# Kernel tuning notes

Hardware: AMD Instinct MI355X
Metric: run time of the kernel (lower is better)

Reference implementation:

```python
import jax, jax.numpy as jnp
from jax import lax
import numpy as np

D_MODEL = 2048
BATCH = 2
SEQ = 4096
DEPTH = 2

GRID_W = 64
CTX_LEN = 256
BRANCH = 1024
N_BRANCH = 3
EPS = 1e-6

RW_HEADS = 16
RW_HD = 64
RW_LORA = 64
RW_GN_EPS = 64e-5
RW_SHIFT = 3 * BRANCH + 4 * RW_LORA

AT_HEADS = 8
AT_KV = 2
AT_HD = 128
Q_BLOCK = 128
ROPE_THETA = 10000.0

ML_HEADS = 4
ML_DK = 128
ML_DV = 256
ML_CHUNK = 128
GATE_CAP = 15.0

IN_SIZES = (RW_SHIFT, BRANCH,
            AT_HEADS * AT_HD, AT_KV * AT_HD, AT_KV * AT_HD, BRANCH,
            ML_HEADS * ML_DK, ML_HEADS * ML_DK, ML_HEADS * ML_DV, BRANCH, 4 * ML_HEADS, BRANCH,
            N_BRANCH * D_MODEL)
D_IN = sum(IN_SIZES)


def rms_norm(x, g):
    xf = x.astype(jnp.float32)
    y = xf * lax.rsqrt(jnp.mean(xf * xf, axis=-1, keepdims=True) + EPS)
    return (y * g.astype(jnp.float32)).astype(x.dtype)


def segment_neighbours(u, n_ctx):
    L = u.shape[1]
    pos = jnp.arange(L)
    zero = jnp.zeros((), u.dtype)
    prev = jnp.pad(u[:, :-1], ((0, 0), (1, 0), (0, 0)))
    nxt = jnp.pad(u[:, 1:], ((0, 0), (0, 1), (0, 0)))
    prev = jnp.where((pos == n_ctx)[None, :, None], zero, prev)
    nxt = jnp.where((pos == n_ctx - 1)[None, :, None], zero, nxt)
    return prev, nxt


def axial_rope(x, cos, sin):
    shp = x.shape
    q = AT_HD // 4
    xs = x.reshape(*shp[:-1], 2, 2, q)
    x1, x2 = xs[..., 0, :], xs[..., 1, :]
    expand = (1,) * (x.ndim - 3)
    c = cos.reshape(cos.shape[0], *expand, 2, q).astype(x.dtype)
    s = sin.reshape(sin.shape[0], *expand, 2, q).astype(x.dtype)
    return jnp.stack([x1 * c - x2 * s, x1 * s + x2 * c], axis=-2).reshape(shp)


def rwkv7_scan(r, w, a, b, k, v):
    Bsz, L, H, N = r.shape

    def step(S, inp):
        r_t, w_t, a_t, b_t, k_t, v_t = inp
        sa = jnp.einsum('bhvk,bhk->bhv', S, a_t)
        S = S * w_t[:, :, None, :] + sa[..., None] * b_t[:, :, None, :] + v_t[..., None] * k_t[:, :, None, :]
        return S, jnp.einsum('bhvk,bhk->bhv', S, r_t)

    S0 = jnp.zeros((Bsz, H, N, N), jnp.float32)
    xs = tuple(jnp.swapaxes(t, 0, 1) for t in (r, w, a, b, k, v))
    _, y = lax.scan(step, S0, xs)
    return jnp.swapaxes(y, 0, 1)


def rwkv7_branch(xr, xk, xv, xwd, xad, w_up, w0, a_up, a0, k_k, k_a, r_k, ln_w, ln_b, bwd):
    f32 = jnp.float32
    Bsz, L, _ = xr.shape
    heads = lambda t: t.astype(f32).reshape(Bsz, L, RW_HEADS, RW_HD)
    r, k, v = heads(xr), heads(xk), heads(xv)
    kk = k * k_k.astype(f32).reshape(RW_HEADS, RW_HD)
    kk = kk / jnp.maximum(jnp.linalg.norm(kk, axis=-1, keepdims=True), 1e-12)
    k_a = k_a.astype(f32).reshape(RW_HEADS, RW_HD)
    outs = []
    for d, order in ((0, None), (1, bwd)):
        wd = xwd[..., d * RW_LORA:(d + 1) * RW_LORA].astype(f32)
        ad = xad[..., d * RW_LORA:(d + 1) * RW_LORA].astype(f32)
        w_log = -jax.nn.softplus(-(w0[d].astype(f32) + jnp.tanh(wd) @ w_up[d].astype(f32))) - 0.5
        decay = heads(jnp.exp(-jnp.exp(w_log)))
        a = heads(jax.nn.sigmoid(a0[d].astype(f32) + ad @ a_up[d].astype(f32)))
        kd = k * (1.0 + (a - 1.0) * k_a)
        seqs = (r, decay, -kk, kk * a, kd, v)
        if order is not None:
            seqs = tuple(jnp.take(t, order, axis=1) for t in seqs)
        y_d = rwkv7_scan(*seqs)
        if order is not None:
            y_d = jnp.take(y_d, order, axis=1)
        outs.append(y_d)
    y = outs[0] + outs[1]
    mu = jnp.mean(y, axis=-1, keepdims=True)
    var = jnp.mean(jnp.square(y - mu), axis=-1, keepdims=True)
    y = (y - mu) * lax.rsqrt(var + RW_GN_EPS) * ln_w.astype(f32).reshape(RW_HEADS, RW_HD) \
        + ln_b.astype(f32).reshape(RW_HEADS, RW_HD)
    bonus = jnp.sum(r * k * r_k.astype(f32), axis=-1, keepdims=True) * v
    return (y + bonus).reshape(Bsz, L, BRANCH)


def gqa_branch(q, k, v, q_g, k_g, cos, sin, n_ctx):
    Bsz, L, _ = q.shape
    grp = AT_HEADS // AT_KV
    q = rms_norm(q.reshape(Bsz, L, AT_KV, grp, AT_HD), q_g)
    k = rms_norm(k.reshape(Bsz, L, AT_KV, AT_HD), k_g)
    v = v.reshape(Bsz, L, AT_KV, AT_HD)
    q = axial_rope(q, cos, sin) * (AT_HD ** -0.5)
    k = axial_rope(k, cos, sin)

    def attend(qb, keys, vals):
        s = jnp.einsum('bqgrd,bkgd->bgrqk', qb, keys).astype(jnp.float32)
        p = jax.nn.softmax(s, axis=-1).astype(vals.dtype)
        return jnp.einsum('bgrqk,bkgd->bqgrd', p, vals)

    out_c = attend(q[:, :n_ctx], k[:, :n_ctx], v[:, :n_ctx]).reshape(Bsz, n_ctx, BRANCH)
    n_lat = L - n_ctx
    nb = n_lat // Q_BLOCK
    ql = q[:, n_ctx:].reshape(Bsz, nb, Q_BLOCK, AT_KV, grp, AT_HD)
    ql = jnp.moveaxis(ql, 1, 0)
    out_l = lax.map(lambda blk: attend(blk, k, v), ql)
    out_l = jnp.moveaxis(out_l, 0, 1).reshape(Bsz, n_lat, BRANCH)
    return jnp.concatenate([out_c, out_l], axis=1)


def mlstm_chunk_scan(q, k, v, logi, logf):
    Bsz, H, L, _ = q.shape
    nc = L // ML_CHUNK
    chunks = lambda t: jnp.moveaxis(t.reshape(Bsz, H, nc, ML_CHUNK, *t.shape[3:]), 2, 0)
    tri = jnp.tril(jnp.ones((ML_CHUNK, ML_CHUNK), bool))

    def step(carry, inp):
        C, n, m = carry
        qc, kc, vc, li, lf = inp
        b = jnp.cumsum(lf, axis=-1)
        g = b[..., -1]
        dmat = jnp.where(tri, b[..., :, None] - b[..., None, :] + li[..., None, :], -jnp.inf)
        m_inter = b + m[..., None]
        m_t = jnp.maximum(m_inter, jnp.max(dmat, axis=-1))
        w_inter = jnp.exp(m_inter - m_t)
        s = jnp.einsum('bhtd,bhsd->bhts', qc, kc) * jnp.exp(dmat - m_t[..., None])
        num = w_inter[..., None] * jnp.einsum('bhtd,bhdv->bhtv', qc, C) + jnp.einsum('bhts,bhsv->bhtv', s, vc)
        den = w_inter * jnp.einsum('bhtd,bhd->bht', qc, n) + jnp.sum(s, axis=-1)
        h = num / jnp.maximum(jnp.abs(den), jnp.exp(-m_t))[..., None]
        loga = g[..., None] - b + li
        m_new = jnp.maximum(g + m, jnp.max(loga, axis=-1))
        carry_scale = jnp.exp(g + m - m_new)
        wa = jnp.exp(loga - m_new[..., None])
        C = carry_scale[..., None, None] * C + jnp.einsum('bhs,bhsd,bhsv->bhdv', wa, kc, vc)
        n = carry_scale[..., None] * n + jnp.einsum('bhs,bhsd->bhd', wa, kc)
        return (C, n, m_new), h

    init = (jnp.zeros((Bsz, H, ML_DK, ML_DV), jnp.float32),
            jnp.zeros((Bsz, H, ML_DK), jnp.float32),
            jnp.zeros((Bsz, H), jnp.float32))
    _, h = lax.scan(step, init, tuple(chunks(t) for t in (q, k, v, logi, logf)))
    return jnp.moveaxis(h, 0, 2).reshape(Bsz, H, L, ML_DV)


def mlstm_branch(q, k, v, o, gate_pre, gate_b, norm_g, bwd):
    f32 = jnp.float32
    Bsz, L, _ = q.shape
    to_heads = lambda t, dh: jnp.swapaxes(t.astype(f32).reshape(Bsz, L, ML_HEADS, dh), 1, 2)
    q = to_heads(q, ML_DK) * (ML_DK ** -0.5)
    k = to_heads(k, ML_DK)
    v = to_heads(v, ML_DV)
    pre = gate_pre.astype(f32).reshape(Bsz, L, 4, ML_HEADS) + gate_b.astype(f32)
    pre = GATE_CAP * jnp.tanh(pre / GATE_CAP)
    pre = jnp.transpose(pre, (0, 2, 3, 1))
    logi = pre[:, 0:2]
    logf = jax.nn.log_sigmoid(pre[:, 2:4])
    h_f = mlstm_chunk_scan(q, k, v, logi[:, 0], logf[:, 0])
    flip = lambda t: jnp.take(t, bwd, axis=2)
    h_b = flip(mlstm_chunk_scan(flip(q), flip(k), flip(v), flip(logi[:, 1]), flip(logf[:, 1])))
    h = jnp.swapaxes(h_f + h_b, 1, 2)
    h = rms_norm(h, norm_g.reshape(ML_HEADS, ML_DV)).reshape(Bsz, L, BRANCH)
    return jax.nn.sigmoid(o.astype(f32)) * h


def hybrid_layer(z, mod_c, mod_l, norm_g, w_in, shift_mu, rw_w_up, rw_w0, rw_a_up, rw_a0,
                 rw_k_k, rw_k_a, rw_r_k, rw_ln_w, rw_ln_b, at_q_g, at_k_g, ml_gate_b, ml_norm_g,
                 w_branch, w_out, cos, sin, bwd, n_ctx):
    Bsz, L, _ = z.shape
    sh_c, sc_c, gt_c = jnp.split(mod_c, 3, axis=-1)
    sh_l, sc_l, gt_l = jnp.split(mod_l, 3, axis=-1)
    z_c, z_l = z[:, :n_ctx], z[:, n_ctx:]
    h = jnp.concatenate([rms_norm(z_c, norm_g) * (1 + sc_c) + sh_c,
                         rms_norm(z_l, norm_g) * (1 + sc_l[:, None]) + sh_l[:, None]], axis=1)
    proj = h @ w_in
    split_idx = tuple(int(i) for i in np.cumsum(IN_SIZES)[:-1])
    (rw_s, rw_g, at_q, at_k, at_v, at_g, ml_q, ml_k, ml_v, ml_o, ml_if, ml_g, merge) = \
        jnp.split(proj, split_idx, axis=-1)

    prev, nxt = segment_neighbours(rw_s, n_ctx)
    rw_s = rw_s + shift_mu[0] * (prev - rw_s) + shift_mu[1] * (nxt - rw_s)
    xr, xk, xv, xwd, xad = jnp.split(rw_s, (BRANCH, 2 * BRANCH, 3 * BRANCH, 3 * BRANCH + 2 * RW_LORA), axis=-1)
    y_a = rwkv7_branch(xr, xk, xv, xwd, xad, rw_w_up, rw_w0, rw_a_up, rw_a0, rw_k_k, rw_k_a,
                       rw_r_k, rw_ln_w, rw_ln_b, bwd).astype(z.dtype) * jax.nn.silu(rw_g)
    y_b = gqa_branch(at_q, at_k, at_v, at_q_g, at_k_g, cos, sin, n_ctx) * jax.nn.silu(at_g)
    y_c = mlstm_branch(ml_q, ml_k, ml_v, ml_o, ml_if, ml_gate_b, ml_norm_g, bwd).astype(z.dtype) * jax.nn.silu(ml_g)

    ys = jnp.stack([y_a, y_b, y_c], axis=2)
    branch = jnp.einsum('blnc,ncd->blnd', ys, w_branch)
    gates = jax.nn.sigmoid(merge).reshape(Bsz, L, N_BRANCH, D_MODEL)
    out = jnp.sum(gates * branch, axis=2) @ w_out
    return jnp.concatenate([z_c + gt_c * out[:, :n_ctx],
                            z_l + gt_l[:, None] * out[:, n_ctx:]], axis=1)


def setup_inputs(seed: int = 0) -> dict:
    key = jax.random.key(seed)
    ks = iter(jax.random.split(key, 40))
    f32 = jnp.float32
    nrm = lambda shape, s: jax.random.normal(next(ks), shape, f32) * s
    D = D_MODEL
    x = nrm((BATCH, SEQ, D), 1.0)
    c = nrm((BATCH, D), 1.0)
    ctx = nrm((BATCH, CTX_LEN, D), 1.0)
    c_ctx = nrm((D,), 1.0)
    norm_g = 1.0 + nrm((DEPTH, D), 0.02)
    w_ada = nrm((DEPTH, D, 3 * D), 0.5 * D ** -0.5)
# ... rest of the reference not shown
```

## Files before the change

### kernel.hip

```cpp
#include <hip/hip_runtime.h>
#include <hip/hip_cooperative_groups.h>
#include <cstdio>
#include <cstdint>

constexpr int D = 2048, BATCH = 2, SEQ = 4096, NCTX = 256, L = NCTX + SEQ, M = BATCH * L, DEPTH = 2;
constexpr int NIN = 17168, NP = 17152;
constexpr int BR = 1024;
constexpr int C_R = 0, C_K = 1024, C_V = 2048, C_WD = 3072, C_AD = 3200, C_RWG = 3328, C_ATQ = 4352, C_ATK = 5376, C_ATV = 5632,
              C_ATG = 5888, C_MLQ = 6912, C_MLK = 7424, C_MLV = 7936, C_MLO = 8960, C_MLG = 9984, C_MRG = 11008;
constexpr int GATE_COL = 9984;
constexpr int SIV = 9 * 64;
constexpr int SIR = 1408;

namespace cg = cooperative_groups;
typedef _Float16 f16;
typedef _Float16 f16x8 __attribute__((ext_vector_type(8)));
typedef _Float16 f16x4 __attribute__((ext_vector_type(4)));
typedef _Float16 f16x2 __attribute__((ext_vector_type(2)));
typedef float f32x4 __attribute__((ext_vector_type(4)));
typedef float f32x2 __attribute__((ext_vector_type(2)));
typedef unsigned u32x4 __attribute__((ext_vector_type(4)));

constexpr size_t MiB = 1u << 20;
constexpr size_t al(size_t x) { return (x + 255) / 256 * 256; }
// ... 122 lines not shown
  for (int m = gw; m < M; m += NGW) {
    const int b = m / L, t = m % L; const float* zr = zrow(a, l, m);
    const float* mv = modv + (size_t)(t < NCTX ? 2 : b) * 6144;
    f32x4 v[8]; float ss = 0.f;
#pragma unroll
    for (int j = 0; j < 8; ++j) { v[j] = *(const f32x4*)(zr + 4 * (lane + 64 * j)); ss += v[j].x * v[j].x + v[j].y * v[j].y + v[j].z * v[j].z + v[j].w * v[j].w; }
    const float rstd = rsqrtf(wave_sum(ss) * (1.f / D) + 1e-6f);
#pragma unroll
    for (int j = 0; j < 8; ++j) { const int k = 4 * (lane + 64 * j);
      const f32x4 g = *(const f32x4*)(ng + k), sh = *(const f32x4*)(mv + k), sc = *(const f32x4*)(mv + 2048 + k);
      v[j] = (v[j] * rstd * g) * (1.f + sc) + sh;
      uint2 o; o.x = pkh(v[j].x, v[j].y); o.y = pkh(v[j].z, v[j].w); *(uint2*)(H + (size_t)m * D + k) = o; }
    float gsum = 0.f;
#pragma unroll 4
    for (int g = 0; g < 16; ++g) { float p = 0.f;
#pragma unroll
      for (int j = 0; j < 8; ++j) { const f32x4 w = *(const f32x4*)(wg + g * 2048 + 4 * (lane + 64 * j)); p += v[j].x * w.x + v[j].y * w.y + v[j].z * w.z + v[j].w * w.w; }
      p = wsum_fast(p); if (lane == g) gsum = p; }
    if (lane < 16) GP[(size_t)m * 16 + lane] = gsum;
  }
}

template <class Epi>
__device__ __forceinline__ void simple_gemm(const f16* A, int lda, const f16* Bt, int ldb, int Mrows, int Ncols, int K, const Epi& epi) {
  const int tid = ltid(), lane = tid & 63, wave = tid >> 6, fr = lane & 15, fq = lane >> 4;
  const int gw = lbid() * 8 + wave, NGW = gridDim.x * 8;
  const int ntn = Ncols / 64, nun = (Mrows / 64) * ntn;
  for (int u = gw; u < nun; u += NGW) {
    const int tm = u / ntn, tn = u % ntn;
    f32x4 acc[4][4];
#pragma unroll
    for (int i = 0; i < 4; ++i)
#pragma unroll
      for (int j = 0; j < 4; ++j) acc[i][j] = (f32x4){0.f, 0.f, 0.f, 0.f};
    const f16* ap = A + (size_t)(tm * 64 + fr) * lda + fq * 8; const f16* bp = Bt + (size_t)(tn * 64 + fr) * ldb + fq * 8;
    for (int k0 = 0; k0 < K; k0 += 32) {
      f16x8 af[4], bf[4];
#pragma unroll
      for (int i = 0; i < 4; ++i) { af[i] = *(const f16x8*)(ap + (size_t)i * 16 * lda + k0); bf[i] = *(const f16x8*)(bp + (size_t)i * 16 * ldb + k0); }
#pragma unroll
      for (int i = 0; i < 4; ++i)
#pragma unroll
        for (int j = 0; j < 4; ++j) acc[i][j] = __builtin_amdgcn_mfma_f32_16x16x32_f16(af[i], bf[j], acc[i][j], 0, 0, 0);
    }
#pragma unroll
    for (int i = 0; i < 4; ++i)
#pragma unroll
      for (int j = 0; j < 4; ++j)
#pragma unroll
        for (int r = 0; r < 4; ++r) epi(tm * 64 + i * 16 + fq * 4 + r, tn * 64 + j * 16 + fr, acc[i][j][r]);
  }
}
struct EpiStoreF16 { f16* O; int ldo; __device__ __forceinline__ void operator()(int m, int n, float v) const { O[(size_t)m * ldo + n] = (f16)v; } };
struct EpiBranch { f16* O; const f16* P; int br; __device__ __forceinline__ void operator()(int m, int n, float v) const {
  const float g = sigm_f((float)P[(size_t)m * NP + C_MRG + br * D + n]); O[(size_t)m * D + n] = (f16)(g * v); } };
struct EpiOut { Args a; int l; __device__ __forceinline__ void operator()(int m, int n, float v) const {
  const int b = m / L, t = m % L; const float gt = ((const float*)(a.ws + WS_MODV))[(size_t)(l * 3 + (t < NCTX ? 2 : b)) * 6144 + 4096 + n];
  ((float*)(a.ws + WS_Z))[(size_t)m * D + n] = zrow(a, l, m)[n] + gt * v; } };


namespace pg8 {
#define PG8_LAS __attribute__((address_space(3)))
constexpr int BM = 256, BK = 64, HALF = 128, HTB = HALF * BK * 2  , STAGE_BYTES = 8 * HTB, NXCD = 8, WGM = 8;
__host__ __device__ __forceinline__ int lds_byte(int r, int c) { const int st = (r >> 4) * 2 + (c >> 5), rr = r & 15, cc = c & 31, ob = rr * 64 + cc * 2; return st * 1024 + (ob ^ (((ob >> 9) & 1) << 5)); }
__host__ __device__ __forceinline__ void stage_rc(int b, int& R, int& C) { const int st = b / 1024, sb = b % 1024, swz = sb ^ (((sb >> 9) & 1) << 5); R = (st >> 1) * 16 + swz / 64; C = (st & 1) * 32 + (swz % 64) / 2; }
__host__ __device__ __forceinline__ int perm32(int rho) { const int n = rho >> 4, i = rho & 15; return 8 * (i >> 2) + 4 * n + (i & 3); }
struct Unit { int pm, pn; };
struct Gemm { const f16* A; const f16* Bt; int lda, ldb, K, pn_grp, a_grp_cols; };
struct StaticOrder {
    int nM, nN, nwg, G, c, pn_off;
    __device__ void init(int M_, int N_, int G_, int c_, int pn_off_ = 0) { nM = M_ / BM; nN = N_ / BM; nwg = nM * nN; G = G_; c = c_; pn_off = pn_off_; }
    __device__ bool next(int i, Unit& u) const {
        const long Lx = (long)i * G + c; if (Lx >= nwg) return false;
        int wgid = (int)Lx; { const int q = nwg / NXCD, r = nwg % NXCD, xcd = wgid % NXCD, off = wgid / NXCD; wgid = (xcd < r ? xcd * (q + 1) : r * (q + 1) + (xcd - r) * q) + off; }
        const int nig = WGM * nN, gid = wgid / nig, fm = gid * WGM, gsz = (nM - fm) < WGM ? (nM - fm) : WGM;
        u.pm = fm + ((wgid % nig) % gsz); u.pn = pn_off + (wgid % nig) / gsz; return true;
    }
};
// ... 81 lines not shown
#undef PG8_LDA
#undef PG8_LDB
#undef PG8_MMA
#undef PG8_WAIT_V
#undef PG8_WAIT_L
#undef PG8_BAR
#undef PG8_SCHED
#undef PG8_UA
#undef PG8_UB
}
struct EpiP { static constexpr bool PERM = true; f16* O; int coff;
    __device__ __forceinline__ void operator()(const f32x4 (&acc)[2][2][4][2], const Unit& u, int wr, int wc, int fr, int fq) const {
        const int row0 = u.pm * BM + wr * 64 + fr, col0 = coff + u.pn * BM + wc * 32 + 8 * fq;
#pragma unroll
        for (int ai = 0; ai < 2; ++ai)
#pragma unroll
            for (int m = 0; m < 4; ++m) { f16* rowp = O + (size_t)(row0 + ai * HALF + m * 16) * NP + col0;
#pragma unroll
                for (int bj = 0; bj < 2; ++bj) { const f32x4 v0 = acc[ai][bj][m][0], v1 = acc[ai][bj][m][1];
                    u32x4 w; w.x = pkh(v0[0], v0[1]); w.y = pkh(v0[2], v0[3]); w.z = pkh(v1[0], v1[1]); w.w = pkh(v1[2], v1[3]);
                    *(u32x4*)(rowp + bj * HALF) = w; } }
    }
};
struct EpiBr { static constexpr bool PERM = true; f16* G3; f16* G3b; const f16* P;
    __device__ __forceinline__ void operator()(const f32x4 (&acc)[2][2][4][2], const Unit& u, int wr, int wc, int fr, int fq) const {
        const int row0 = u.pm * BM + wr * 64 + fr, colg = u.pn * BM + wc * 32 + 8 * fq, br = u.pn >> 3, col0 = colg - br * D;
        f16* Ob = br == 0 ? G3 : G3b + (size_t)(br - 1) * M * D;
#pragma unroll
        for (int ai = 0; ai < 2; ++ai)
#pragma unroll
            for (int m = 0; m < 4; ++m) { const int row = row0 + ai * HALF + m * 16;
#pragma unroll
                for (int bj = 0; bj < 2; ++bj) { const f32x4 v0 = acc[ai][bj][m][0], v1 = acc[ai][bj][m][1];
                    const f16x8 gp = *(const f16x8*)(P + (size_t)row * NP + C_MRG + colg + bj * HALF);
                    float gg[8];
#pragma unroll
                    for (int e = 0; e < 8; ++e) gg[e] = 1.f / (1.f + __expf(-(float)gp[e]));
                    u32x4 w; w.x = pkh(v0[0] * gg[0], v0[1] * gg[1]); w.y = pkh(v0[2] * gg[2], v0[3] * gg[3]); w.z = pkh(v1[0] * gg[4], v1[1] * gg[5]); w.w = pkh(v1[2] * gg[6], v1[3] * gg[7]);
                    *(u32x4*)(Ob + (size_t)row * D + col0 + bj * HALF) = w; } }
    }
};
struct EpiZ { static constexpr bool PERM = false; Args a; int l;
    __device__ __forceinline__ void operator()(const f32x4 (&acc)[2][2][4][2], const Unit& u, int wr, int wc, int fr, int fq) const {
        const int row0 = u.pm * BM + wr * 64 + fr, col0 = u.pn * BM + wc * 32 + 4 * fq;
        float* Z = (float*)(a.ws + WS_Z); const float* modv = (const float*)(a.ws + WS_MODV) + (size_t)l * 3 * 6144 + 4096;
#pragma unroll
        for (int ai = 0; ai < 2; ++ai)
#pragma unroll
            for (int m = 0; m < 4; ++m) { const int row = row0 + ai * HALF + m * 16; const int b = row / L, t = row % L;
                const float* zr = zrow(a, l, row); const float* gt = modv + (size_t)(t < NCTX ? 2 : b) * 6144;
#pragma unroll
                for (int bj = 0; bj < 2; ++bj)
#pragma unroll
                    for (int n = 0; n < 2; ++n) { const int c = col0 + bj * HALF + n * 16;
                        const f32x4 zo = *(const f32x4*)(zr + c), gv = *(const f32x4*)(gt + c);
                        *(f32x4*)(Z + (size_t)row * D + c) = zo + gv * acc[ai][bj][m][n]; } }
    }
};
}

__device__ __forceinline__ float shifted(const f16* P, const float* mu, int m, int col) {
// ... 104 lines not shown
  const int ax = lane >> 5, fi = lane & 31;
  if (part & 2)
  for (int m = gw; m < M; m += NGW) {
    const int t = m % L; const f16* pr = P + (size_t)m * NP;
    float x1[10], x2[10], ss[10];
#pragma unroll
    for (int hh = 0; hh < 10; ++hh) { const int src = hh < 8 ? C_ATQ + hh * 128 : C_ATK + (hh - 8) * 128; x1[hh] = (float)pr[src + ax * 64 + fi]; x2[hh] = (float)pr[src + ax * 64 + 32 + fi]; ss[hh] = x1[hh] * x1[hh] + x2[hh] * x2[hh]; }
    const f16x4 vc = *(const f16x4*)(pr + C_ATV + 4 * lane);
#pragma unroll
    for (int hh = 0; hh < 10; ++hh) ss[hh] = wsum_fast(ss[hh]);
    f32x2 cs = {1.f, 0.f};
    if (t >= NCTX) { const int n = t - NCTX; cs = cst[(ax == 0 ? n / 64 : n % 64) * 32 + fi]; }
#pragma unroll
    for (int hh = 0; hh < 10; ++hh) { const float* g = (hh < 8 ? a.in[18] : a.in[19]) + l * 128; const float rstd = rsqrtf(ss[hh] * (1.f / 128.f) + 1e-6f);
      const float y1 = x1[hh] * rstd * g[ax * 64 + fi], y2 = x2[hh] * rstd * g[ax * 64 + 32 + fi];
      f16* dst = hh < 8 ? QN + (size_t)m * 1024 + hh * 128 : KN + (size_t)m * 512 + (hh - 8) * 128;
      dst[ax * 64 + fi] = (f16)(y1 * cs.x - y2 * cs.y); dst[ax * 64 + 32 + fi] = (f16)(y1 * cs.y + y2 * cs.x); }
    *(f16x4*)(KN + (size_t)m * 512 + 256 + 4 * lane) = vc;
  }
}

__device__ __forceinline__ int scan_tok(int dir, int i) { return dir == 0 ? i : (i < NCTX ? NCTX - 1 - i : L - 1 - (i - NCTX)); }

__device__ __forceinline__ void rwkv_scan_naive(const Args& a, int u) {
  const int tid = ltid(); if (tid >= 64) return;
  const int dir = u & 1, bh = u >> 1, b = bh >> 4, h = bh & 15;
  const float* SI = (const float*)(a.ws + WS_SI) + (size_t)bh * L * SIV;
  float* Y = (float*)(a.ws + WS_YRW) + (size_t)dir * M * 1024;
  float S[64];
#pragma unroll
  for (int k = 0; k < 64; ++k) S[k] = 0.f;
  for (int i = 0; i < L; ++i) {
    const int t = scan_tok(dir, i); const float* p = SI + (size_t)t * SIV; const float* pd = p + (3 + 3 * dir) * 64;
    const float v = p[128 + tid];
    float sa = 0.f;
#pragma unroll
    for (int k = 0; k < 64; ++k) sa -= S[k] * p[64 + k];
    float y = 0.f;
#pragma unroll
    for (int k = 0; k < 64; ++k) { S[k] = S[k] * pd[k] + sa * pd[64 + k] + v * pd[128 + k]; y += S[k] * p[k]; }
    Y[((size_t)b * L + t) * 1024 + h * 64 + tid] = y;
  }
}

__device__ __forceinline__ void mlstm_naive(const Args& a, int l, int u, unsigned char* lds) {
  const int tid = ltid();
  const int dir = u & 1, bh = u >> 1, b = bh >> 2, h = bh & 3;
  const f16* P = (const f16*)(a.ws + WS_P); const float* GP = (const float*)(a.ws + WS_GPRE); const float* gb = a.in[20] + l * 16;
  float* HM = (float*)(a.ws + WS_HM) + (size_t)dir * M * 1024;
  float* qk = (float*)lds;
  float* den_s = qk + 256;
  float C[128];
#pragma unroll
  for (int d = 0; d < 128; ++d) C[d] = 0.f;
  float mrun = 0.f;
  const float bi = gb[dir * 4 + h], bf = gb[(2 + dir) * 4 + h];
  for (int i = 0; i < L; ++i) {
    const int t = scan_tok(dir, i); const size_t m = (size_t)b * L + t;
    __syncthreads();
    if (tid < 128) qk[tid] = (float)P[m * NP + C_MLQ + h * 128 + tid] * 0.08838834764831845f;
    else if (tid < 256) qk[tid] = (float)P[m * NP + C_MLK + h * 128 + (tid - 128)];
    const float pi = GP[m * 16 + dir * 4 + h] + bi, pf = GP[m * 16 + (2 + dir) * 4 + h] + bf;
    const float li = 15.f * tanhf(pi * (1.f / 15.f)), lf = -softplus_f(-15.f * tanhf(pf * (1.f / 15.f)));
    const float mnew = fmaxf(lf + mrun, li); const float fi = expf(lf + mrun - mnew), ii = expf(li - mnew); mrun = mnew;
    const float vv = tid < 256 ? (float)P[m * NP + C_MLV + h * 256 + tid] : 1.f;
    __syncthreads();
    float num = 0.f;
    if (tid <= 256) {
      const float iv = ii * vv;
#pragma unroll
      for (int d = 0; d < 128; ++d) { C[d] = fi * C[d] + iv * qk[128 + d]; num += C[d] * qk[d]; }
      if (tid == 256) den_s[0] = num;
    }
    __syncthreads();
    if (tid < 256) { const float den = den_s[0]; HM[m * 1024 + h * 256 + tid] = num / fmaxf(fabsf(den), expf(-mnew)); }
  }
}

__device__ __forceinline__ void attn_naive(const Args& a, int first_block, int nblocks, unsigned char* lds) {
  const int tid = ltid(), lane = tid & 63, wave = tid >> 6;
  const f16* P = (const f16*)(a.ws + WS_P); const f16* QN = (const f16*)(a.ws + WS_QN); const f16* KN = (const f16*)(a.ws + WS_KN);
  float* AO = (float*)(a.ws + WS_AO);
  float* qs = (float*)lds + wave * 128;
  const int gw = (lbid() - first_block) * 8 + wave, NGW = nblocks * 8;
  for (int u = gw; u < BATCH * 8 * L; u += NGW) {
    const int b = u / (8 * L), hq = (u / L) % 8, t = u % L, g = hq >> 2; const size_t m = (size_t)b * L + t;
    const int nkeys = t < NCTX ? NCTX : L;
    qs[lane] = (float)QN[m * 1024 + hq * 128 + lane] * 0.08838834764831845f; qs[64 + lane] = (float)QN[m * 1024 + hq * 128 + 64 + lane] * 0.08838834764831845f;
    asm volatile("s_waitcnt lgkmcnt(0)" ::: "memory");
    float mrun = -1e30f, lsum = 0.f, o0 = 0.f, o1 = 0.f;
    for (int kb = 0; kb < nkeys; kb += 64) {
      const f16* kr = KN + ((size_t)b * L + kb + lane) * 512 + g * 128; float s = 0.f;
#pragma unroll
      for (int d8 = 0; d8 < 16; ++d8) { const f16x8 kv = *(const f16x8*)(kr + d8 * 8);
#pragma unroll
        for (int e = 0; e < 8; ++e) s += qs[d8 * 8 + e] * (float)kv[e]; }
      const float mnew = fmaxf(mrun, wave_max(s)); const float p = expf(s - mnew), al = expf(mrun - mnew);
      lsum = lsum * al + wave_sum(p); o0 *= al; o1 *= al; mrun = mnew;
      const f16* vr = P + ((size_t)b * L + kb) * NP + C_ATV + g * 128 + 2 * lane;
      for (int j = 0; j < 64; ++j) { const float pj = __shfl(p, j); const f16x2 vv = *(const f16x2*)(vr + (size_t)j * NP); o0 += pj * (float)vv.x; o1 += pj * (float)vv.y; }
    }
    const float inv = 1.f / lsum; AO[m * 1024 + hq * 128 + 2 * lane] = o0 * inv; AO[m * 1024 + hq * 128 + 2 * lane + 1] = o1 * inv;
  }
}


namespace rw {
constexpr int T = 32;
constexpr int STEPF = 6 * 64;
constexpr int BUFF = T * STEPF;
template <int CTRL> __device__ __forceinline__ float dpp(float x) { return __int_as_float(__builtin_amdgcn_update_dpp(0, __float_as_int(x), CTRL, 0xF, 0xF, true)); }
__device__ __forceinline__ float red8(float x) { x += dpp<0xB1>(x); x += dpp<0x4E>(x); x += dpp<0x141>(x); return x; }
struct Ops { f32x4 r0, r1, k0, k1, w0, w1, b0, b1, d0, d1; f32x2 v; };
typedef __attribute__((address_space(3))) const float lcf;
__device__ __forceinline__ void ld_ops(Ops& o, lcf* st, lcf* vp) {
  o.r0 = *(const __attribute__((address_space(3))) f32x4*)(st); o.r1 = *(const __attribute__((address_space(3))) f32x4*)(st + 4);
  o.k0 = *(const __attribute__((address_space(3))) f32x4*)(st + 64); o.k1 = *(const __attribute__((address_space(3))) f32x4*)(st + 68);
  o.w0 = *(const __attribute__((address_space(3))) f32x4*)(st + 192); o.w1 = *(const __attribute__((address_space(3))) f32x4*)(st + 196);
  o.b0 = *(const __attribute__((address_space(3))) f32x4*)(st + 256); o.b1 = *(const __attribute__((address_space(3))) f32x4*)(st + 260);
  o.d0 = *(const __attribute__((address_space(3))) f32x4*)(st + 320); o.d1 = *(const __attribute__((address_space(3))) f32x4*)(st + 324);
  o.v = *(const __attribute__((address_space(3))) f32x2*)(vp);
}
__device__ __forceinline__ f32x2 step(float (&S0)[8], float (&S1)[8], const Ops& o, f32x2& yp) {
  float kk[8] = {o.k0[0], o.k0[1], o.k0[2], o.k0[3], o.k1[0], o.k1[1], o.k1[2], o.k1[3]};
  float r[8] = {o.r0[0], o.r0[1], o.r0[2], o.r0[3], o.r1[0], o.r1[1], o.r1[2], o.r1[3]};
  float w[8] = {o.w0[0], o.w0[1], o.w0[2], o.w0[3], o.w1[0], o.w1[1], o.w1[2], o.w1[3]};
  float bb[8] = {o.b0[0], o.b0[1], o.b0[2], o.b0[3], o.b1[0], o.b1[1], o.b1[2], o.b1[3]};
  float kd[8] = {o.d0[0], o.d0[1], o.d0[2], o.d0[3], o.d1[0], o.d1[1], o.d1[2], o.d1[3]};
  float a0 = 0.f, a1 = 0.f, c0 = 0.f, c1 = 0.f;
// ... 27 lines not shown
    const int lt = tid - 256;
    u32x4 regs[7];
    auto issue = [&](int c) {
#pragma unroll
      for (int j = 0; j < 7; ++j) { const int un = lt + 256 * j, s = un / 56, q = un % 56; const int t = scan_tok(dir, c * T + s);
        regs[j] = *(const u32x4*)(SIb + (size_t)t * SIR + (q < 24 ? q * 16 : 384 + dir * 512 + (q - 24) * 16)); }
    };
    auto commit = [&](int c) {
      float* dst = sbuf + (c & 1) * BUFF;
#pragma unroll
      for (int j = 0; j < 7; ++j) { const int un = lt + 256 * j, s = un / 56, q = un % 56; float* d0 = dst + s * STEPF;
        if (q >= 24 && q < 40) { *(u32x4*)(d0 + 192 + (q - 24) * 4) = regs[j]; }
        else { const f16x8 hv = __builtin_bit_cast(f16x8, regs[j]); float* dd = d0 + (q < 24 ? q * 8 : (q < 48 ? 256 + (q - 40) * 8 : 320 + (q - 48) * 8));
          *(f32x4*)dd = (f32x4){(float)hv[0], (float)hv[1], (float)hv[2], (float)hv[3]}; *(f32x4*)(dd + 4) = (f32x4){(float)hv[4], (float)hv[5], (float)hv[6], (float)hv[7]}; } }
    };
    issue(0); commit(0);
    __syncthreads();
    for (int c = 0; c < NC; ++c) {
      if (c + 1 < NC) { issue(c + 1); commit(c + 1); }
      __syncthreads();
    }
  } else {
    const int p = tid >> 3, ks = tid & 7;
    float S0[8], S1[8];
#pragma unroll
    for (int k = 0; k < 8; ++k) { S0[k] = 0.f; S1[k] = 0.f; }
    __syncthreads();
    for (int c = 0; c < NC; ++c) {
      lcf* buf = (lcf*)(sbuf + (c & 1) * BUFF) + ks * 8; lcf* vb = (lcf*)(sbuf + (c & 1) * BUFF) + 128 + 2 * p;
      const int t0 = scan_tok(dir, c * T), sg = dir ? -1 : 1;
      float* yp_ = Y + (size_t)t0 * 1024 + 2 * p;
      Ops A, B;
      ld_ops(A, buf, vb);
      f32x2 yp = {0.f, 0.f};
#pragma unroll 2
      for (int s = 0; s < T; s += 2) {
        ld_ops(B, buf + (s + 1) * STEPF, vb + (s + 1) * STEPF);
        const f32x2 ya = step(S0, S1, A, yp);
        if (ks == 0 && s > 0) *(f32x2*)(yp_ + (ptrdiff_t)sg * (s - 1) * 1024) = ya;
        if (s + 2 < T) ld_ops(A, buf + (s + 2) * STEPF, vb + (s + 2) * STEPF);
        const f32x2 yb = step(S0, S1, B, yp);
        if (ks == 0) *(f32x2*)(yp_ + (ptrdiff_t)sg * s * 1024) = yb;
      }
      { const f32x2 yl = {red8(yp.x), red8(yp.y)}; if (ks == 0) *(f32x2*)(yp_ + (ptrdiff_t)sg * (T - 1) * 1024) = yl; }
      __syncthreads();
    }
  }
}
}


namespace ml {
constexpr int PT = 136;
constexpr int OFF_Q = 0, OFF_K = 128 * PT * 2, OFF_KT = 2 * 128 * PT * 2, OFF_VT = 3 * 128 * PT * 2, OFF_CT = OFF_VT + 80 * PT * 2, OFF_SC = OFF_CT + 80 * PT * 2;
constexpr int LDS_NEED = OFF_SC + 6 * 512 + 256 + 64;
static_assert(LDS_NEED <= LDS_BYTES, "mLSTM LDS");
constexpr int NCH = L / 128;
#define MFMA16(a_, b_, c_) __builtin_amdgcn_mfma_f32_16x16x32_f16(a_, b_, c_, 0, 0, 0)
__device__ __forceinline__ void mlstm_unit(const Args& a, int l, int u, unsigned char* lds) {
  const int tid = ltid(), lane = tid & 63, w = __builtin_amdgcn_readfirstlane(tid >> 6), fr = lane & 15, fq = lane >> 4;
  const int dir = u & 1, vs = (u >> 1) & 3, bh = u >> 3, b = bh >> 2, h = bh & 3;
  const f16* P = (const f16*)(a.ws + WS_P) + (size_t)b * L * NP; const float* GP = (const float*)(a.ws + WS_GPRE) + (size_t)b * L * 16; const float* gb = a.in[20] + l * 16;
  float* HM = (float*)(a.ws + WS_HM) + (size_t)dir * M * 1024 + (size_t)b * L * 1024 + h * 256 + vs * 64;
  f16* Qs = (f16*)(lds + OFF_Q); f16* Ks = (f16*)(lds + OFF_K); f16* KTs = (f16*)(lds + OFF_KT); f16* VTs = (f16*)(lds + OFF_VT); f16* CTs = (f16*)(lds + OFF_CT);
  float* sc = (float*)(lds + OFF_SC); float* li = sc; float* bcs = sc + 128; float* uu = sc + 256; float* Mx = sc + 384; float* wint = sc + 512; float* emt = sc + 640; f16* wah = (f16*)(sc + 768);
  const float bi = gb[dir * 4 + h], bfg = gb[(2 + dir) * 4 + h];
  __syncthreads();
  for (int i = tid; i < 16 * PT; i += NT) VTs[64 * PT + i] = (f16)(i < PT ? 1.f : 0.f);
  for (int i = tid; i < 80 * PT; i += NT) CTs[i] = (f16)0.f;
// ... 417 lines not shown
            asm volatile("s_waitcnt vmcnt(0)" ::: "memory");
            const unsigned og = xb_add(&bar[XB_TOP], 1u);
            const unsigned tg = og / nx;
            if (og + 1u == (tg + 1u) * nx) xb_add(&bar[XB_TOPGEN], 1u);
            else XB_SPIN(xb_ld(&bar[XB_TOPGEN]) == tg, bar);
            __builtin_amdgcn_fence(__ATOMIC_ACQUIRE, "agent");
            xb_add(&bar[XB_XGEN(x)], 1u);
            asm volatile("s_waitcnt vmcnt(0)" ::: "memory");
        } else {
            XB_SPIN(xb_ld(&bar[XB_XGEN(x)]) == gen, bar);
            __builtin_amdgcn_fence(__ATOMIC_ACQUIRE, "agent");
            asm volatile("s_waitcnt vmcnt(0)" ::: "memory");
        }
    }
    __syncthreads();
}

__device__ __forceinline__ int mix_grab(unsigned* ctr, volatile unsigned* slot) {
  __syncthreads();
  if (ltid() == 0) *slot = __hip_atomic_fetch_add(ctr, 1u, __ATOMIC_RELAXED, __HIP_MEMORY_SCOPE_AGENT);
  __syncthreads();
  return (int)*slot;
}
constexpr int NSCAN = 64;
constexpr int NT_RW = 13;
__device__ __forceinline__ void ph_mix(const Args& a, int l, unsigned char* lds) {
  const int bx = lbid();
  if (bx < NSCAN) { rw::scan_unit(a, bx, lds); return; }
  const int NB = gridDim.x - NSCAN;
  unsigned* bar2 = (unsigned*)(a.ws + WS_CTL) + 8192 + l * XCD_BAR_WORDS;
  volatile XLAS unsigned* st2 = (volatile XLAS unsigned*)((XLAS unsigned char*)lds + (LDS_BYTES - 48));
  if (ltid() < 2) st2[ltid()] = 0u;
  __syncthreads();
  if (ltid() == 0) (void)xb_add(&bar2[XB_XCNT(xb_xcc_id())], 1u);
  { pg8::Gemm g{(const f16*)(a.ws + WS_H), (const f16*)(a.ws + WS_WIN) + (size_t)NT_RW * 256 * D, D, D, D, 1 << 20, 0}; pg8::StaticOrder So; So.init(M, NP - NT_RW * 256, NB, bx - NSCAN);
    pg8::gemm_phase((PG8_LAS unsigned char*)lds, g, So, pg8::EpiP{(f16*)(a.ws + WS_P), NT_RW * 256}); }
  sub_barrier(bar2, st2, (unsigned)NB);
  ph_prep(a, l, lds, 2, NSCAN, NB);
  sub_barrier(bar2, st2, (unsigned)NB);
  unsigned* ctr = (unsigned*)(a.ws + WS_CTL) + 64 * (1 + l);
  volatile unsigned* slot = (volatile unsigned*)(lds + LDS_BYTES - 64);
  int u = mix_grab(ctr, slot);
  while (u < 64) { ml::mlstm_unit(a, l, u, lds); u = mix_grab(ctr, slot); }
  while (u < 336) { att::attn_unit(a, u - 64, (char*)lds); u = mix_grab(ctr, slot); }
  sub_barrier(bar2, st2, (unsigned)NB);
  ph_post(a, l, 2, NSCAN, NB);
  sub_barrier(bar2, st2, (unsigned)NB);
  { pg8::Gemm g{(const f16*)(a.ws + WS_Y), (const f16*)(a.ws + WS_WBR), 3072, BR, BR, 8, 1024}; pg8::StaticOrder So; So.init(M, 2 * D, NB, bx - NSCAN, 8);
    pg8::gemm_phase((PG8_LAS unsigned char*)lds, g, So, pg8::EpiBr{(f16*)(a.ws + WS_G3), (f16*)(a.ws + WS_G3B), (const f16*)(a.ws + WS_P)}); }
  if (l + 1 < DEPTH) ph_convert(a, l + 1, lds, 1, NSCAN, NB);
}

__global__ void __launch_bounds__(NT) mega(Args a) {
  extern __shared__ __attribute__((aligned(16))) unsigned char lds[];
  { volatile XLAS unsigned* st0 = (volatile XLAS unsigned*)((XLAS unsigned char*)lds + (LDS_BYTES - 48)); if (threadIdx.x < 6) st0[threadIdx.x] = 0u; }
  __syncthreads();
  (void)xcd_barrier_post((unsigned*)(a.ws + WS_CTL) + 4096, (volatile XLAS unsigned*)((XLAS unsigned char*)lds + (LDS_BYTES - 32)));
#define GRID_SYNC() do { XcdBarrier xb_; xb_.bar = (unsigned*)(a.ws + WS_CTL) + 4096; xb_.x = xb_xcc_id(); xb_.st = (volatile XLAS unsigned*)((XLAS unsigned char*)lds + (LDS_BYTES - 32)); xcd_barrier(xb_); } while (0)
  const f16* P = (const f16*)(a.ws + WS_P);
  ph_modv(a, lds); __syncthreads(); ph_convert(a, 0, lds, 3);
  GRID_SYNC();
#pragma unroll 1
  for (int l = 0; l < DEPTH; ++l) {
    if (l > 0) { ph_convert(a, l, lds, 2); __syncthreads(); }
    ph_norm(a, l, lds);
    GRID_SYNC();
    { pg8::Gemm g{(const f16*)(a.ws + WS_H), (const f16*)(a.ws + WS_WIN), D, D, D, 1 << 20, 0}; pg8::StaticOrder So; So.init(M, NT_RW * 256, gridDim.x, lbid());
      pg8::gemm_phase((PG8_LAS unsigned char*)lds, g, So, pg8::EpiP{(f16*)(a.ws + WS_P), 0}); }
    GRID_SYNC();
    ph_prep(a, l, lds, 1);
    GRID_SYNC();
    ph_mix(a, l, lds);
    GRID_SYNC();
    ph_post(a, l, 1);
    GRID_SYNC();
    { pg8::Gemm g{(const f16*)(a.ws + WS_Y), (const f16*)(a.ws + WS_WBR), 3072, BR, BR, 8, 1024}; pg8::StaticOrder So; So.init(M, D, gridDim.x, lbid());
      pg8::gemm_phase((PG8_LAS unsigned char*)lds, g, So, pg8::EpiBr{(f16*)(a.ws + WS_G3), (f16*)(a.ws + WS_G3B), P}); }
    GRID_SYNC();
    ph_sum3(a);
    GRID_SYNC();
    { pg8::Gemm g{(const f16*)(a.ws + WS_MRG), (const f16*)(a.ws + WS_WOUT), D, D, D, 1 << 20, 0}; pg8::StaticOrder So; So.init(M, D, gridDim.x, lbid());
      pg8::gemm_phase((PG8_LAS unsigned char*)lds, g, So, pg8::EpiZ{a, l}); }
    GRID_SYNC();
  }
  ph_final(a);
}

extern "C" void kernel_launch(void* const* d_in, const int* in_sizes, int n_in, void* d_out, int out_size, void* d_ws, size_t ws_size, hipStream_t stream) {
  static int grid_blocks = 0;
  if (grid_blocks == 0) {
    if (n_in != 25 || out_size != BATCH * SEQ * D || ws_size < WS_END) { fprintf(stderr, "kernel_launch: bad shapes n_in %d out %d ws %zu (need %zu)\n", n_in, out_size, ws_size, (size_t)WS_END); grid_blocks = -1; return; }
    if (hipFuncSetAttribute((const void*)mega, hipFuncAttributeMaxDynamicSharedMemorySize, LDS_BYTES) != hipSuccess) { fprintf(stderr, "kernel_launch: LDS attribute failed\n"); grid_blocks = -1; return; }
    int dev = 0, cus = 0, per_cu = 0;
    hipGetDevice(&dev); hipDeviceGetAttribute(&cus, hipDeviceAttributeMultiprocessorCount, dev);
    if (hipOccupancyMaxActiveBlocksPerMultiprocessor(&per_cu, (const void*)mega, NT, LDS_BYTES) != hipSuccess || per_cu < 1) { fprintf(stderr, "kernel_launch: occupancy query says %d\n", per_cu); (void)hipGetLastError(); per_cu = 1; }
    grid_blocks = cus * 1;
    fprintf(stderr, "kernel_launch: cus %d per_cu %d grid %d\n", cus, per_cu, grid_blocks);
  }
  if (grid_blocks < 0) return;
  (void)hipMemsetAsync((char*)d_ws + WS_CTL, 0, 65536, stream);
  Args a{};
  for (int i = 0; i < 25; ++i) a.in[i] = (const float*)d_in[i];
  a.out = (float*)d_out; a.ws = (unsigned char*)d_ws;
  hipLaunchKernelGGL(mega, dim3(grid_blocks), dim3(NT), LDS_BYTES, stream, a);
  const hipError_t e = hipPeekAtLastError();
// ... 3 lines not shown
```

Baseline: 3.961 ms.

## Fuse branch merge into branch GEMM epilogue and split-K tail GEMM for ragged rows

Folds the three-branch sum into the branch GEMM epilogue, which now adds the two precomputed branch outputs and writes the merged tensor directly. This removes the separate sum3 phase and one grid barrier. The big-tile GEMMs now cover only the first 8192 rows, and the 512 leftover rows go through a new split-K tail GEMM that reduces partial sums in LDS, so the last tile wave is less imbalanced. Smaller changes: the RWKV scan raises wave priority and drops a per-lane store predicate, and dead naive reference kernels are deleted.

```diff
diff --git a/kernel.hip b/kernel.hip
--- a/kernel.hip
+++ b/kernel.hip
@@ -168,38 +168,49 @@
 }
 
 template <class Epi>
-__device__ __forceinline__ void simple_gemm(const f16* A, int lda, const f16* Bt, int ldb, int Mrows, int Ncols, int K, const Epi& epi) {
-  const int tid = ltid(), lane = tid & 63, wave = tid >> 6, fr = lane & 15, fq = lane >> 4;
-  const int gw = lbid() * 8 + wave, NGW = gridDim.x * 8;
-  const int ntn = Ncols / 64, nun = (Mrows / 64) * ntn;
-  for (int u = gw; u < nun; u += NGW) {
+__device__ __forceinline__ void tail_gemm(const f16* A, int lda, const f16* Bt, int ldb, int m0, int Mrows, int Ncols, int K, unsigned char* lds, const Epi& epi) {
+  const int tid = ltid(), lane = tid & 63, wave = __builtin_amdgcn_readfirstlane(tid >> 6), fr = lane & 15, fq = lane >> 4;
+  const int ntn = Ncols / 64, nun = (Mrows / 64) * ntn, KW = K / 8;
+  float* part = (float*)lds;
+  for (int u = lbid(); u < nun; u += (int)gridDim.x) {
     const int tm = u / ntn, tn = u % ntn;
     f32x4 acc[4][4];
 #pragma unroll
     for (int i = 0; i < 4; ++i)
 #pragma unroll
       for (int j = 0; j < 4; ++j) acc[i][j] = (f32x4){0.f, 0.f, 0.f, 0.f};
-    const f16* ap = A + (size_t)(tm * 64 + fr) * lda + fq * 8; const f16* bp = Bt + (size_t)(tn * 64 + fr) * ldb + fq * 8;
-    for (int k0 = 0; k0 < K; k0 += 32) {
-      f16x8 af[4], bf[4];
-#pragma unroll
-      for (int i = 0; i < 4; ++i) { af[i] = *(const f16x8*)(ap + (size_t)i * 16 * lda + k0); bf[i] = *(const f16x8*)(bp + (size_t)i * 16 * ldb + k0); }
+    const f16* ap = A + (size_t)(m0 + tm * 64 + fr) * lda + wave * KW + fq * 8; const f16* bp = Bt + (size_t)(tn * 64 + fr) * ldb + wave * KW + fq * 8;
+    for (int k0 = 0; k0 < KW; k0 += 64) {
+      f16x8 af[4], bf[4], an[4], bn[4];
+#pragma unroll
+      for (int i = 0; i < 4; ++i) { af[i] = *(const f16x8*)(ap + (size_t)i * 16 * lda + k0); bf[i] = *(const f16x8*)(bp + (size_t)i * 16 * ldb + k0);
+                                    an[i] = *(const f16x8*)(ap + (size_t)i * 16 * lda + k0 + 32); bn[i] = *(const f16x8*)(bp + (size_t)i * 16 * ldb + k0 + 32); }
 #pragma unroll
       for (int i = 0; i < 4; ++i)
 #pragma unroll
-        for (int j = 0; j < 4; ++j) acc[i][j] = __builtin_amdgcn_mfma_f32_16x16x32_f16(af[i], bf[j], acc[i][j], 0, 0, 0);
-    }
+        for (int j = 0; j < 4; ++j) { acc[i][j] = __builtin_amdgcn_mfma_f32_16x16x32_f16(af[i], bf[j], acc[i][j], 0, 0, 0); acc[i][j] = __builtin_amdgcn_mfma_f32_16x16x32_f16(an[i], bn[j], acc[i][j], 0, 0, 0); }
+    }
+    __syncthreads();
 #pragma unroll
     for (int i = 0; i < 4; ++i)
 #pragma unroll
       for (int j = 0; j < 4; ++j)
 #pragma unroll
-        for (int r = 0; r < 4; ++r) epi(tm * 64 + i * 16 + fq * 4 + r, tn * 64 + j * 16 + fr, acc[i][j][r]);
-  }
-}
-struct EpiStoreF16 { f16* O; int ldo; __device__ __forceinline__ void operator()(int m, int n, float v) const { O[(size_t)m * ldo + n] = (f16)v; } };
+        for (int r = 0; r < 4; ++r) part[((wave * 16 + i * 4 + j) * 4 + r) * 64 + lane] = acc[i][j][r];
+    __syncthreads();
+#pragma unroll
+    for (int q = 0; q < 2; ++q) { const int f = 2 * wave + q, i = f >> 2, j = f & 3;
+#pragma unroll
+      for (int r = 0; r < 4; ++r) { float v = 0.f;
+#pragma unroll
+        for (int w8 = 0; w8 < 8; ++w8) v += part[((w8 * 16 + f) * 4 + r) * 64 + lane];
+        epi(m0 + tm * 64 + i * 16 + fq * 4 + r, tn * 64 + j * 16 + fr, v); } }
+  }
+}
 struct EpiBranch { f16* O; const f16* P; int br; __device__ __forceinline__ void operator()(int m, int n, float v) const {
   const float g = sigm_f((float)P[(size_t)m * NP + C_MRG + br * D + n]); O[(size_t)m * D + n] = (f16)(g * v); } };
+struct EpiBranchMerge { f16* MRG; const f16* G3b; const f16* P; __device__ __forceinline__ void operator()(int m, int n, float v) const {
+  const float g = sigm_f((float)P[(size_t)m * NP + C_MRG + n]); MRG[(size_t)m * D + n] = (f16)(g * v + (float)G3b[(size_t)m * D + n] + (float)G3b[(size_t)M * D + (size_t)m * D + n]); } };
 struct EpiOut { Args a; int l; __device__ __forceinline__ void operator()(int m, int n, float v) const {
   const int b = m / L, t = m % L; const float gt = ((const float*)(a.ws + WS_MODV))[(size_t)(l * 3 + (t < NCTX ? 2 : b)) * 6144 + 4096 + n];
   ((float*)(a.ws + WS_Z))[(size_t)m * D + n] = zrow(a, l, m)[n] + gt * v; } };
@@ -327,10 +338,10 @@
                     *(u32x4*)(rowp + bj * HALF) = w; } }
     }
 };
-struct EpiBr { static constexpr bool PERM = true; f16* G3; f16* G3b; const f16* P;
+struct EpiBr { static constexpr bool PERM = true; f16* G3; f16* G3b; const f16* P; f16* MRG;
     __device__ __forceinline__ void operator()(const f32x4 (&acc)[2][2][4][2], const Unit& u, int wr, int wc, int fr, int fq) const {
         const int row0 = u.pm * BM + wr * 64 + fr, colg = u.pn * BM + wc * 32 + 8 * fq, br = u.pn >> 3, col0 = colg - br * D;
-        f16* Ob = br == 0 ? G3 : G3b + (size_t)(br - 1) * M * D;
+        f16* Ob = MRG ? MRG : G3b + (size_t)(br - 1) * M * D;
 #pragma unroll
         for (int ai = 0; ai < 2; ++ai)
 #pragma unroll
@@ -338,10 +349,13 @@
 #pragma unroll
                 for (int bj = 0; bj < 2; ++bj) { const f32x4 v0 = acc[ai][bj][m][0], v1 = acc[ai][bj][m][1];
                     const f16x8 gp = *(const f16x8*)(P + (size_t)row * NP + C_MRG + colg + bj * HALF);
-                    float gg[8];
-#pragma unroll
-                    for (int e = 0; e < 8; ++e) gg[e] = 1.f / (1.f + __expf(-(float)gp[e]));
-                    u32x4 w; w.x = pkh(v0[0] * gg[0], v0[1] * gg[1]); w.y = pkh(v0[2] * gg[2], v0[3] * gg[3]); w.z = pkh(v1[0] * gg[4], v1[1] * gg[5]); w.w = pkh(v1[2] * gg[6], v1[3] * gg[7]);
+                    float o[8];
+#pragma unroll
+                    for (int e = 0; e < 8; ++e) o[e] = (e < 4 ? v0[e] : v1[e - 4]) * __builtin_amdgcn_rcpf(1.f + __expf(-(float)gp[e]));
+                    if (MRG) { const f16x8 x1 = *(const f16x8*)(G3b + (size_t)row * D + col0 + bj * HALF), x2 = *(const f16x8*)(G3b + (size_t)M * D + (size_t)row * D + col0 + bj * HALF);
+#pragma unroll
+                        for (int e = 0; e < 8; ++e) o[e] += (float)x1[e] + (float)x2[e]; }
+                    u32x4 w; w.x = pkh(o[0], o[1]); w.y = pkh(o[2], o[3]); w.z = pkh(o[4], o[5]); w.w = pkh(o[6], o[7]);
                     *(u32x4*)(Ob + (size_t)row * D + col0 + bj * HALF) = w; } }
     }
 };
@@ -492,89 +506,6 @@
 
 __device__ __forceinline__ int scan_tok(int dir, int i) { return dir == 0 ? i : (i < NCTX ? NCTX - 1 - i : L - 1 - (i - NCTX)); }
 
-__device__ __forceinline__ void rwkv_scan_naive(const Args& a, int u) {
-  const int tid = ltid(); if (tid >= 64) return;
-  const int dir = u & 1, bh = u >> 1, b = bh >> 4, h = bh & 15;
-  const float* SI = (const float*)(a.ws + WS_SI) + (size_t)bh * L * SIV;
-  float* Y = (float*)(a.ws + WS_YRW) + (size_t)dir * M * 1024;
-  float S[64];
-#pragma unroll
-  for (int k = 0; k < 64; ++k) S[k] = 0.f;
-  for (int i = 0; i < L; ++i) {
-    const int t = scan_tok(dir, i); const float* p = SI + (size_t)t * SIV; const float* pd = p + (3 + 3 * dir) * 64;
-    const float v = p[128 + tid];
-    float sa = 0.f;
-#pragma unroll
-    for (int k = 0; k < 64; ++k) sa -= S[k] * p[64 + k];
-    float y = 0.f;
-#pragma unroll
-    for (int k = 0; k < 64; ++k) { S[k] = S[k] * pd[k] + sa * pd[64 + k] + v * pd[128 + k]; y += S[k] * p[k]; }
-    Y[((size_t)b * L + t) * 1024 + h * 64 + tid] = y;
-  }
-}
-
-__device__ __forceinline__ void mlstm_naive(const Args& a, int l, int u, unsigned char* lds) {
-  const int tid = ltid();
-  const int dir = u & 1, bh = u >> 1, b = bh >> 2, h = bh & 3;
-  const f16* P = (const f16*)(a.ws + WS_P); const float* GP = (const float*)(a.ws + WS_GPRE); const float* gb = a.in[20] + l * 16;
-  float* HM = (float*)(a.ws + WS_HM) + (size_t)dir * M * 1024;
-  float* qk = (float*)lds;
-  float* den_s = qk + 256;
-  float C[128];
-#pragma unroll
-  for (int d = 0; d < 128; ++d) C[d] = 0.f;
-  float mrun = 0.f;
-  const float bi = gb[dir * 4 + h], bf = gb[(2 + dir) * 4 + h];
-  for (int i = 0; i < L; ++i) {
-    const int t = scan_tok(dir, i); const size_t m = (size_t)b * L + t;
-    __syncthreads();
-    if (tid < 128) qk[tid] = (float)P[m * NP + C_MLQ + h * 128 + tid] * 0.08838834764831845f;
-    else if (tid < 256) qk[tid] = (float)P[m * NP + C_MLK + h * 128 + (tid - 128)];
-    const float pi = GP[m * 16 + dir * 4 + h] + bi, pf = GP[m * 16 + (2 + dir) * 4 + h] + bf;
-    const float li = 15.f * tanhf(pi * (1.f / 15.f)), lf = -softplus_f(-15.f * tanhf(pf * (1.f / 15.f)));
-    const float mnew = fmaxf(lf + mrun, li); const float fi = expf(lf + mrun - mnew), ii = expf(li - mnew); mrun = mnew;
-    const float vv = tid < 256 ? (float)P[m * NP + C_MLV + h * 256 + tid] : 1.f;
-    __syncthreads();
-    float num = 0.f;
-    if (tid <= 256) {
-      const float iv = ii * vv;
-#pragma unroll
-      for (int d = 0; d < 128; ++d) { C[d] = fi * C[d] + iv * qk[128 + d]; num += C[d] * qk[d]; }
-      if (tid == 256) den_s[0] = num;
-    }
-    __syncthreads();
-    if (tid < 256) { const float den = den_s[0]; HM[m * 1024 + h * 256 + tid] = num / fmaxf(fabsf(den), expf(-mnew)); }
-  }
-}
-
-__device__ __forceinline__ void attn_naive(const Args& a, int first_block, int nblocks, unsigned char* lds) {
-  const int tid = ltid(), lane = tid & 63, wave = tid >> 6;
-  const f16* P = (const f16*)(a.ws + WS_P); const f16* QN = (const f16*)(a.ws + WS_QN); const f16* KN = (const f16*)(a.ws + WS_KN);
-  float* AO = (float*)(a.ws + WS_AO);
-  float* qs = (float*)lds + wave * 128;
-  const int gw = (lbid() - first_block) * 8 + wave, NGW = nblocks * 8;
-  for (int u = gw; u < BATCH * 8 * L; u += NGW) {
-    const int b = u / (8 * L), hq = (u / L) % 8, t = u % L, g = hq >> 2; const size_t m = (size_t)b * L + t;
-    const int nkeys = t < NCTX ? NCTX : L;
-    qs[lane] = (float)QN[m * 1024 + hq * 128 + lane] * 0.08838834764831845f; qs[64 + lane] = (float)QN[m * 1024 + hq * 128 + 64 + lane] * 0.08838834764831845f;
-    asm volatile("s_waitcnt lgkmcnt(0)" ::: "memory");
-    float mrun = -1e30f, lsum = 0.f, o0 = 0.f, o1 = 0.f;
-    for (int kb = 0; kb < nkeys; kb += 64) {
-      const f16* kr = KN + ((size_t)b * L + kb + lane) * 512 + g * 128; float s = 0.f;
-#pragma unroll
-      for (int d8 = 0; d8 < 16; ++d8) { const f16x8 kv = *(const f16x8*)(kr + d8 * 8);
-#pragma unroll
-        for (int e = 0; e < 8; ++e) s += qs[d8 * 8 + e] * (float)kv[e]; }
-      const float mnew = fmaxf(mrun, wave_max(s)); const float p = expf(s - mnew), al = expf(mrun - mnew);
-      lsum = lsum * al + wave_sum(p); o0 *= al; o1 *= al; mrun = mnew;
-      const f16* vr = P + ((size_t)b * L + kb) * NP + C_ATV + g * 128 + 2 * lane;
-      for (int j = 0; j < 64; ++j) { const float pj = __shfl(p, j); const f16x2 vv = *(const f16x2*)(vr + (size_t)j * NP); o0 += pj * (float)vv.x; o1 += pj * (float)vv.y; }
-    }
-    const float inv = 1.f / lsum; AO[m * 1024 + hq * 128 + 2 * lane] = o0 * inv; AO[m * 1024 + hq * 128 + 2 * lane + 1] = o1 * inv;
-  }
-}
-
-
 namespace rw {
 constexpr int T = 32;
 constexpr int STEPF = 6 * 64;
@@ -648,6 +579,7 @@
     }
   } else {
     const int p = tid >> 3, ks = tid & 7;
+    __builtin_amdgcn_s_setprio(2);
     float S0[8], S1[8];
 #pragma unroll
     for (int k = 0; k < 8; ++k) { S0[k] = 0.f; S1[k] = 0.f; }
@@ -663,14 +595,15 @@
       for (int s = 0; s < T; s += 2) {
         ld_ops(B, buf + (s + 1) * STEPF, vb + (s + 1) * STEPF);
         const f32x2 ya = step(S0, S1, A, yp);
-        if (ks == 0 && s > 0) *(f32x2*)(yp_ + (ptrdiff_t)sg * (s - 1) * 1024) = ya;
+        if (s > 0) *(f32x2*)(yp_ + (ptrdiff_t)sg * (s - 1) * 1024) = ya;
         if (s + 2 < T) ld_ops(A, buf + (s + 2) * STEPF, vb + (s + 2) * STEPF);
         const f32x2 yb = step(S0, S1, B, yp);
-        if (ks == 0) *(f32x2*)(yp_ + (ptrdiff_t)sg * s * 1024) = yb;
+        *(f32x2*)(yp_ + (ptrdiff_t)sg * s * 1024) = yb;
       }
       { const f32x2 yl = {red8(yp.x), red8(yp.y)}; if (ks == 0) *(f32x2*)(yp_ + (ptrdiff_t)sg * (T - 1) * 1024) = yl; }
       __syncthreads();
     }
+    __builtin_amdgcn_s_setprio(0);
   }
 }
 }
@@ -1134,6 +1067,7 @@
   __syncthreads();
   return (int)*slot;
 }
+constexpr int MFULL = 8192;
 constexpr int NSCAN = 64;
 constexpr int NT_RW = 13;
 __device__ __forceinline__ void ph_mix(const Args& a, int l, unsigned char* lds) {
@@ -1159,7 +1093,7 @@
   ph_post(a, l, 2, NSCAN, NB);
   sub_barrier(bar2, st2, (unsigned)NB);
   { pg8::Gemm g{(const f16*)(a.ws + WS_Y), (const f16*)(a.ws + WS_WBR), 3072, BR, BR, 8, 1024}; pg8::StaticOrder So; So.init(M, 2 * D, NB, bx - NSCAN, 8);
-    pg8::gemm_phase((PG8_LAS unsigned char*)lds, g, So, pg8::EpiBr{(f16*)(a.ws + WS_G3), (f16*)(a.ws + WS_G3B), (const f16*)(a.ws + WS_P)}); }
+    pg8::gemm_phase((PG8_LAS unsigned char*)lds, g, So, pg8::EpiBr{(f16*)(a.ws + WS_G3), (f16*)(a.ws + WS_G3B), (const f16*)(a.ws + WS_P), nullptr}); }
   if (l + 1 < DEPTH) ph_convert(a, l + 1, lds, 1, NSCAN, NB);
 }
 
@@ -1186,13 +1120,13 @@
     GRID_SYNC();
     ph_post(a, l, 1);
     GRID_SYNC();
-    { pg8::Gemm g{(const f16*)(a.ws + WS_Y), (const f16*)(a.ws + WS_WBR), 3072, BR, BR, 8, 1024}; pg8::StaticOrder So; So.init(M, D, gridDim.x, lbid());
-      pg8::gemm_phase((PG8_LAS unsigned char*)lds, g, So, pg8::EpiBr{(f16*)(a.ws + WS_G3), (f16*)(a.ws + WS_G3B), P}); }
+    { pg8::Gemm g{(const f16*)(a.ws + WS_Y), (const f16*)(a.ws + WS_WBR), 3072, BR, BR, 8, 1024}; pg8::StaticOrder So; So.init(MFULL, D, gridDim.x, lbid());
+      pg8::gemm_phase((PG8_LAS unsigned char*)lds, g, So, pg8::EpiBr{(f16*)(a.ws + WS_G3), (f16*)(a.ws + WS_G3B), P, (f16*)(a.ws + WS_MRG)});
+      tail_gemm((const f16*)(a.ws + WS_Y), 3072, (const f16*)(a.ws + WS_WBR), BR, MFULL, M - MFULL, D, BR, lds, EpiBranchMerge{(f16*)(a.ws + WS_MRG), (const f16*)(a.ws + WS_G3B), P}); }
     GRID_SYNC();
-    ph_sum3(a);
-    GRID_SYNC();
-    { pg8::Gemm g{(const f16*)(a.ws + WS_MRG), (const f16*)(a.ws + WS_WOUT), D, D, D, 1 << 20, 0}; pg8::StaticOrder So; So.init(M, D, gridDim.x, lbid());
-      pg8::gemm_phase((PG8_LAS unsigned char*)lds, g, So, pg8::EpiZ{a, l}); }
+    { pg8::Gemm g{(const f16*)(a.ws + WS_MRG), (const f16*)(a.ws + WS_WOUT), D, D, D, 1 << 20, 0}; pg8::StaticOrder So; So.init(MFULL, D, gridDim.x, lbid());
+      pg8::gemm_phase((PG8_LAS unsigned char*)lds, g, So, pg8::EpiZ{a, l});
+      tail_gemm((const f16*)(a.ws + WS_MRG), D, (const f16*)(a.ws + WS_WOUT), D, MFULL, M - MFULL, D, D, lds, EpiOut{a, l}); }
     GRID_SYNC();
   }
   ph_final(a);
```

New measurement: 3.804 ms. 1.04x faster.
